# Performance work log

Hardware: AMD Instinct MI355X
Metric: run time of the kernel (lower is better)

The kernel has to match this reference:

```python
"""One inference step of a Hymba-style hybrid streaming encoder (DEPTH layers).

Each layer has one pre-RMSNorm mixer sub-layer. A single combined input projection
produces, from the normalised residual, columns partitioned between two parallel
head groups:
  group A (8 heads x 64): chunked attention over the own chunk + previous 8 chunks
           (CHUNK=64, 576-key band) with a learned per-head bias indexed by clipped
           relative distance (streaming Conformer / U2 style);
  group B (8 heads x 64): forgetting attention (FoX): softmax logits plus
           sum_{s<j<=t} log sigmoid(w_f.x_j + b_f), per-frame causal, no other
           positional encoding, swept in 128-query blocks.
Each group also gets a SiLU gate path of its own width (Mamba-style widening) that
multiplies the group output; both gated outputs are concatenated and sent through
one output projection, added to the residual. A final RMSNorm follows the stack.

Inputs:
  x_prompt      (BATCH, SEQ, D_MODEL)            first frames of new streams (pos 0..SEQ-1)
  x_sample      (DEC_BATCH, DEC_SEQ, D_MODEL)    next frames of running streams (pos PAST_LEN..)
  cache_a_k/v   (DEPTH, DEC_BATCH, LA, H_A, HEAD_DIM)  LA = min(8*CHUNK, PAST_LEN) newest rows
  cache_b_k/v   (DEPTH, DEC_BATCH, PAST_LEN, H_B, HEAD_DIM)
  cache_b_logf  (DEPTH, DEC_BATCH, PAST_LEN, H_B)   per-row, per-head log forget value
  weights: norm_gain (DEPTH,D), w_in (DEPTH,D,D_IN), b_forget (DEPTH,H_B),
           rel_bias (DEPTH,H_A,2*MAX_REL+1), w_out (DEPTH,D_MIX,D), final_gain (D,)
Output tuple:
  (y_prompt (BATCH,SEQ,D), y_sample (DEC_BATCH,DEC_SEQ,D),
   new_a_k_prompt, new_a_v_prompt (DEPTH,BATCH,min(8*CHUNK,SEQ),H_A,HEAD_DIM),
   new_b_k_prompt, new_b_v_prompt (DEPTH,BATCH,SEQ,H_B,HEAD_DIM),
   new_b_logf_prompt (DEPTH,BATCH,SEQ,H_B),
   new_a_k_sample, new_a_v_sample (DEPTH,DEC_BATCH,DEC_SEQ,H_A,HEAD_DIM),
   new_b_k_sample, new_b_v_sample (DEPTH,DEC_BATCH,DEC_SEQ,H_B,HEAD_DIM),
   new_b_logf_sample (DEPTH,DEC_BATCH,DEC_SEQ,H_B))
"""
import jax, jax.numpy as jnp
from jax import lax
import numpy as np


D_MODEL = 1024
BATCH = 32
SEQ = 2048
DEPTH = 1
DEC_BATCH = 8
DEC_SEQ = 32
PAST_LEN = 2048

CHUNK = 64
N_LEFT_CHUNKS = 8
LEFT_WINDOW = N_LEFT_CHUNKS * CHUNK
BAND = LEFT_WINDOW + CHUNK
HEAD_DIM = 64
D_MIX = D_MODEL
D_A = D_MIX // 2
D_B = D_MIX - D_A
H_A = D_A // HEAD_DIM
H_B = D_B // HEAD_DIM
MAX_REL = 128
N_REL = 2 * MAX_REL + 1
Q_BLOCK = 128
RMS_EPS = 1e-6
MASK_VALUE = -1e30
IN_SIZES = [D_A, D_A, D_A, D_A, D_B, D_B, D_B, D_B, H_B]
D_IN = sum(IN_SIZES)
IN_SPLITS = [int(s) for s in np.cumsum(IN_SIZES)[:-1]]


def rmsnorm(x, g):
    xf = x.astype(jnp.float32)
    y = xf * lax.rsqrt(jnp.mean(xf * xf, axis=-1, keepdims=True) + RMS_EPS)
    return (y * g.astype(jnp.float32)).astype(x.dtype)


def project(h, w_in, b_f):
    """Single combined input projection, columns partitioned among the head groups."""
    B, S, _ = h.shape
    z = jnp.einsum('bsd,de->bse', h, w_in)
    qa, ka, va, ga, qb, kb, vb, gb, zf = jnp.split(z, IN_SPLITS, axis=-1)
    heads_a = lambda t: t.reshape(B, S, H_A, HEAD_DIM)
    heads_b = lambda t: t.reshape(B, S, H_B, HEAD_DIM)
    logf = jax.nn.log_sigmoid(zf.astype(jnp.float32) + b_f.astype(jnp.float32))
    return heads_a(qa), heads_a(ka), heads_a(va), ga, heads_b(qb), heads_b(kb), heads_b(vb), gb, logf


def rel_bias_lookup(rel_bias, rel):
    idx = jnp.clip(rel, -MAX_REL, MAX_REL) + MAX_REL
    return rel_bias[:, idx].astype(jnp.float32)


def band_attend(q, k, v, bias, valid):
    s = jnp.einsum('bqhd,bkhd->bhqk', q, k).astype(jnp.float32) * (HEAD_DIM ** -0.5) + bias[None]
    s = jnp.where(valid[None, None], s, MASK_VALUE)
    p = jax.nn.softmax(s, axis=-1)
    return jnp.einsum('bhqk,bkhd->bqhd', p.astype(v.dtype), v)


def forget_attend(q, k, v, cq, ck, valid):
    s = jnp.einsum('bqhd,bkhd->bhqk', q, k).astype(jnp.float32) * (HEAD_DIM ** -0.5)
    s = s + jnp.transpose(cq, (0, 2, 1))[..., :, None] - jnp.transpose(ck, (0, 2, 1))[..., None, :]
    s = jnp.where(valid[None, None], s, MASK_VALUE)
    p = jax.nn.softmax(s, axis=-1)
    return jnp.einsum('bhqk,bkhd->bqhd', p.astype(v.dtype), v)


def chunk_attn_prompt(q, k, v, rel_bias):
    """Group A, no history: each chunk attends to its gathered 9-chunk key band."""
    B, S, H, D = q.shape
    nc = S // CHUNK
    pad = ((0, 0), (LEFT_WINDOW, 0), (0, 0), (0, 0))
    kp = jnp.pad(k, pad)
    vp = jnp.pad(v, pad)
    qc = jnp.swapaxes(q.reshape(B, nc, CHUNK, H, D), 0, 1)
    i = jnp.arange(CHUNK)[:, None]
    j = jnp.arange(BAND)[None, :]
    bias = rel_bias_lookup(rel_bias, i + LEFT_WINDOW - j)

    def one_chunk(args):
        n, qn = args
        kn = lax.dynamic_slice_in_dim(kp, n * CHUNK, BAND, axis=1)
        vn = lax.dynamic_slice_in_dim(vp, n * CHUNK, BAND, axis=1)
        valid = (n * CHUNK - LEFT_WINDOW + j) >= 0
        return band_attend(qn, kn, vn, bias, valid)

    out = lax.map(one_chunk, (jnp.arange(nc), qc))
    return jnp.swapaxes(out, 0, 1).reshape(B, S, H, D)


def chunk_attn_sample(q, k, v, cache_k, cache_v, rel_bias):
    """Group A, new chunk starting at PAST_LEN: reads cached band rows + own chunk."""
    T = q.shape[1]
    L = cache_k.shape[1]
    kc = jnp.concatenate([cache_k.astype(k.dtype), k], axis=1)
    vc = jnp.concatenate([cache_v.astype(v.dtype), v], axis=1)
    rel = jnp.arange(T)[:, None] + L - jnp.arange(L + T)[None, :]
    bias = rel_bias_lookup(rel_bias, rel)
    valid = jnp.ones((T, L + T), dtype=bool)
    return band_attend(q, kc, vc, bias, valid)


def forget_attn_prompt(q, k, v, logf):
    """Group B, no history: per-frame causal FoX attention in 128-query blocks."""
    B, S, H, D = q.shape
    nb = S // Q_BLOCK
    c = jnp.cumsum(logf, axis=1)
    qb = jnp.swapaxes(q.reshape(B, nb, Q_BLOCK, H, D), 0, 1)
    cb = jnp.swapaxes(c.reshape(B, nb, Q_BLOCK, H), 0, 1)
    kpos = jnp.arange(S)

    def one_block(args):
        n, qn, cn = args
        qpos = n * Q_BLOCK + jnp.arange(Q_BLOCK)
        valid = kpos[None, :] <= qpos[:, None]
        return forget_attend(qn, k, v, cn, c, valid)

    out = lax.map(one_block, (jnp.arange(nb), qb, cb))
    return jnp.swapaxes(out, 0, 1).reshape(B, S, H, D)


def forget_attn_sample(q, k, v, logf, cache_k, cache_v, cache_logf):
    """Group B with the full cached past (positions 0..PAST_LEN-1)."""
    T = q.shape[1]
    P = cache_k.shape[1]
    kc = jnp.concatenate([cache_k.astype(k.dtype), k], axis=1)
    vc = jnp.concatenate([cache_v.astype(v.dtype), v], axis=1)
    c = jnp.cumsum(jnp.concatenate([cache_logf.astype(jnp.float32), logf], axis=1), axis=1)
    cq = c[:, P:]
    valid = jnp.arange(P + T)[None, :] <= (P + jnp.arange(T))[:, None]
    return forget_attend(q, kc, vc, cq, c, valid)


def merge_out(oa, ga, ob, gb, w_out):
    B, S = oa.shape[:2]
    ya = oa.reshape(B, S, D_A) * jax.nn.silu(ga)
    yb = ob.reshape(B, S, D_B) * jax.nn.silu(gb)
    return jnp.einsum('bse,ed->bsd', jnp.concatenate([ya, yb], axis=-1), w_out)


def setup_inputs(seed: int = 0) -> dict:
    key = jax.random.key(seed)
    ks = jax.random.split(key, 16)
    la = min(LEFT_WINDOW, PAST_LEN)
    f32 = jnp.float32
    return {
        "x_prompt": jax.random.normal(ks[0], (BATCH, SEQ, D_MODEL), f32),
        "x_sample": jax.random.normal(ks[1], (DEC_BATCH, DEC_SEQ, D_MODEL), f32),
        "cache_a_k": jax.random.normal(ks[2], (DEPTH, DEC_BATCH, la, H_A, HEAD_DIM), f32),
        "cache_a_v": jax.random.normal(ks[3], (DEPTH, DEC_BATCH, la, H_A, HEAD_DIM), f32),
        "cache_b_k": jax.random.normal(ks[4], (DEPTH, DEC_BATCH, PAST_LEN, H_B, HEAD_DIM), f32),
        "cache_b_v": jax.random.normal(ks[5], (DEPTH, DEC_BATCH, PAST_LEN, H_B, HEAD_DIM), f32),
        "cache_b_logf": jax.nn.log_sigmoid(1.0 + 0.5 * jax.random.normal(ks[6], (DEPTH, DEC_BATCH, PAST_LEN, H_B), f32)),
        "norm_gain": 1.0 + 0.01 * jax.random.normal(ks[7], (DEPTH, D_MODEL), f32),
        "w_in": jax.random.normal(ks[8], (DEPTH, D_MODEL, D_IN), f32) * D_MODEL ** -0.5,
        "b_forget": 1.0 + 0.1 * jax.random.normal(ks[9], (DEPTH, H_B), f32),
        "rel_bias": 0.1 * jax.random.normal(ks[10], (DEPTH, H_A, N_REL), f32),
        "w_out": jax.random.normal(ks[11], (DEPTH, D_MIX, D_MODEL), f32) * D_MIX ** -0.5,
        "final_gain": 1.0 + 0.01 * jax.random.normal(ks[12], (D_MODEL,), f32),
    }


def reference(x_prompt, x_sample, cache_a_k, cache_a_v, cache_b_k, cache_b_v, cache_b_logf,
              norm_gain, w_in, b_forget, rel_bias, w_out, final_gain):
    xp = x_prompt
    xs = x_sample
    a_k_p, a_v_p, b_k_p, b_v_p, b_f_p = [], [], [], [], []
    a_k_s, a_v_s, b_k_s, b_v_s, b_f_s = [], [], [], [], []
    keep_a = min(LEFT_WINDOW, xp.shape[1])
    for l in range(DEPTH):
        hp = rmsnorm(xp, norm_gain[l])
        qa, ka, va, ga, qb, kb, vb, gb, logf = project(hp, w_in[l], b_forget[l])
        oa = chunk_attn_prompt(qa, ka, va, rel_bias[l])
        ob = forget_attn_prompt(qb, kb, vb, logf)
        xp = xp + merge_out(oa, ga, ob, gb, w_out[l])
        a_k_p.append(ka[:, -keep_a:])
        a_v_p.append(va[:, -keep_a:])
        b_k_p.append(kb)
        b_v_p.append(vb)
        b_f_p.append(logf)

        hs = rmsnorm(xs, norm_gain[l])
        qa, ka, va, ga, qb, kb, vb, gb, logf = project(hs, w_in[l], b_forget[l])
        oa = chunk_attn_sample(qa, ka, va, cache_a_k[l], cache_a_v[l], rel_bias[l])
        ob = forget_attn_sample(qb, kb, vb, logf, cache_b_k[l], cache_b_v[l], cache_b_logf[l])
        xs = xs + merge_out(oa, ga, ob, gb, w_out[l])
        a_k_s.append(ka)
        a_v_s.append(va)
        b_k_s.append(kb)
        b_v_s.append(vb)
        b_f_s.append(logf)

    y_prompt = rmsnorm(xp, final_gain)
    y_sample = rmsnorm(xs, final_gain)
    return (y_prompt, y_sample,
            jnp.stack(a_k_p), jnp.stack(a_v_p), jnp.stack(b_k_p), jnp.stack(b_v_p), jnp.stack(b_f_p),
            jnp.stack(a_k_s), jnp.stack(a_v_s), jnp.stack(b_k_s), jnp.stack(b_v_s), jnp.stack(b_f_s))
```

## Files before the change

kernel.hip:

```cpp
#include <hip/hip_runtime.h>
#include <hip/hip_cooperative_groups.h>
#include <cstdio>
#include <cstdint>
namespace cg = cooperative_groups;
namespace pg8 {
#define PG8_LAS __attribute__((address_space(3)))
typedef unsigned short bf16_t;
typedef short bf16x8 __attribute__((ext_vector_type(8)));
typedef float f32x4 __attribute__((ext_vector_type(4)));
typedef unsigned u32x4 __attribute__((ext_vector_type(4)));
constexpr int BM = 256, BK = 64, HALF = 128, HTB = HALF * BK * 2  , STAGE_BYTES = 8 * HTB, NXCD = 8, WGM = 8;

__host__ __device__ __forceinline__ int lds_byte(int r, int c) { const int st = (r >> 4) * 2 + (c >> 5), rr = r & 15, cc = c & 31, ob = rr * 64 + cc * 2; return st * 1024 + (ob ^ (((ob >> 9) & 1) << 5)); }
__host__ __device__ __forceinline__ void stage_rc(int b, int& R, int& C) { const int st = b / 1024, sb = b % 1024, swz = sb ^ (((sb >> 9) & 1) << 5); R = (st >> 1) * 16 + swz / 64; C = (st & 1) * 32 + (swz % 64) / 2; }
__host__ __device__ __forceinline__ int perm32(int rho) { const int n = rho >> 4, i = rho & 15; return 8 * (i >> 2) + 4 * n + (i & 3); }

struct Unit { int pm, pn; };
struct Gemm { const bf16_t* A; const bf16_t* Bt; int M, N, K; };

struct StaticOrder {
    int nM, nN, nwg, G, c;
    __host__ __device__ void init(int M, int N, int G_, int c_) { nM = M / BM; nN = N / BM; nwg = nM * nN; G = G_; c = c_; }
    __host__ __device__ bool next(int i, Unit& u) const {
        const long L = (long)i * G + c; if (L >= nwg) return false;
// ... 4 lines not shown
    __device__ __forceinline__ void a_ready(const Unit&) const {}
    __device__ __forceinline__ void done(const Unit&) const {}
};
__device__ __forceinline__ unsigned cvt_pk_bf16(float lo, float hi) { unsigned r; asm volatile("v_cvt_pk_bf16_f32 %0, %1, %2" : "=v"(r) : "v"(lo), "v"(hi)); return r; }
typedef float f32x2 __attribute__((ext_vector_type(2)));
template <class Epi, class Sched, bool ALIGN_EPI = false, bool SP2 = false>
__device__ __forceinline__ void gemm_phase(PG8_LAS unsigned char* lds, const Gemm g, const Sched& S, const Epi& E, const int tid) {
    const int wid = __builtin_amdgcn_readfirstlane(tid >> 6), lane = tid & 63, wr = wid >> 2, wc = wid & 3, fr = lane & 15, fq = lane >> 4;
    const int K = g.K, nt = K / BK;
    unsigned voffA[2], voffB[2];
#pragma unroll
    for (int i = 0; i < 2; ++i) { int R, C; stage_rc(tid * 16 + i * 8192, R, C); const int Rb = Epi::PERM ? ((R & ~31) + perm32(R & 31)) : R;
        voffA[i] = (unsigned)(R * K + C) * 2u; voffB[i] = (unsigned)(Rb * K + C) * 2u; }
    const size_t kstep = (size_t)(BK * 2);
    const size_t hstep = (size_t)HALF * K * 2;
    const size_t tstep = 2 * hstep;
    const unsigned ldsw = (unsigned)wid * 1024u;
    const int aoff = lds_byte(wr * 64 + fr, fq * 8), boff = lds_byte(wc * 32 + fr, fq * 8);
#define PG8_SA(b, h) (((b) * 2 + (h)) * HTB)
#define PG8_SB(b, h) ((4 + (b) * 2 + (h)) * HTB)
#define PG8_STAGE(bufoff, gbase, voff) do { _Pragma("unroll") for (int _i = 0; _i < 2; ++_i) \
        __builtin_amdgcn_global_load_lds((const unsigned*)((const char*)(gbase) + (voff)[_i]), (PG8_LAS unsigned*)(lds + (bufoff) + ldsw + _i * 8192), 16, 0, 0); } while (0)
#define PG8_LDA(dst, b, h) do { _Pragma("unroll") for (int m = 0; m < 4; ++m) _Pragma("unroll") for (int k = 0; k < 2; ++k) dst[m][k] = *(const PG8_LAS bf16x8*)(lds + PG8_SA(b, h) + aoff + m * 2048 + k * 1024); } while (0)
#define PG8_LDB(dst, b, h) do { _Pragma("unroll") for (int n = 0; n < 2; ++n) _Pragma("unroll") for (int k = 0; k < 2; ++k) dst[n][k] = *(const PG8_LAS bf16x8*)(lds + PG8_SB(b, h) + boff + n * 2048 + k * 1024); } while (0)
#define PG8_MMA(ai, bj, At, Bt) do { __builtin_amdgcn_s_setprio(1); _Pragma("unroll") for (int m = 0; m < 4; ++m) _Pragma("unroll") for (int n = 0; n < 2; ++n) _Pragma("unroll") for (int k = 0; k < 2; ++k) \
        acc[ai][bj][m][n] = __builtin_amdgcn_mfma_f32_16x16x32_bf16(Bt[n][k], At[m][k], acc[ai][bj][m][n], 0, 0, 0); __builtin_amdgcn_s_setprio(0); } while (0)
#define PG8_WAIT_V(n) asm volatile("s_waitcnt vmcnt(" #n ")" ::: "memory")
#define PG8_WAIT_L(n) asm volatile("s_waitcnt lgkmcnt(" #n ")" ::: "memory")
#define PG8_BAR __builtin_amdgcn_s_barrier()
#define PG8_SCHED __builtin_amdgcn_sched_barrier(0)
    Unit cur, nxt; int ui = 0;
    if (!S.next(0, cur)) return;
    f32x4 acc[2][2][4][2];
#pragma unroll
    for (int a = 0; a < 2; ++a)
#pragma unroll
        for (int b = 0; b < 2; ++b)
#pragma unroll
            for (int m = 0; m < 4; ++m)
#pragma unroll
                for (int n = 0; n < 2; ++n) acc[a][b][m][n] = (f32x4){0.f, 0.f, 0.f, 0.f};
    bf16x8 At[4][2], B0[2][2], B1[2][2];
    const char* cA = (const char*)g.A + (size_t)cur.pm * tstep; const char* cB = (const char*)g.Bt + (size_t)cur.pn * tstep;
    S.a_ready(cur);
    if constexpr (SP2) {
        PG8_STAGE(PG8_SB(0, 0), cB, voffB); PG8_STAGE(PG8_SB(0, 1), cB + hstep, voffB); PG8_STAGE(PG8_SA(0, 0), cA, voffA); PG8_STAGE(PG8_SA(0, 1), cA + hstep, voffA);
        if (wr == 1) PG8_BAR;
        PG8_WAIT_V(2); PG8_BAR;
        PG8_STAGE(PG8_SB(1, 0), cB + kstep, voffB); PG8_STAGE(PG8_SA(1, 0), cA + kstep, voffA); PG8_STAGE(PG8_SB(1, 1), cB + hstep + kstep, voffB);
        PG8_WAIT_V(6); PG8_BAR;
    } else {
        PG8_STAGE(PG8_SB(0, 0), cB, voffB); PG8_STAGE(PG8_SA(0, 0), cA, voffA); PG8_STAGE(PG8_SB(0, 1), cB + hstep, voffB); PG8_STAGE(PG8_SA(0, 1), cA + hstep, voffA);
        if (wr == 1) PG8_BAR;
        PG8_WAIT_V(4); PG8_BAR;
        PG8_STAGE(PG8_SB(1, 0), cB + kstep, voffB); PG8_STAGE(PG8_SA(1, 0), cA + kstep, voffA); PG8_STAGE(PG8_SB(1, 1), cB + hstep + kstep, voffB);
        PG8_WAIT_V(6); PG8_BAR;
    }
    for (;;) {
        const bool has_next = S.next(ui + 1, nxt);
        const char* nA = has_next ? (const char*)g.A + (size_t)nxt.pm * tstep : cA; const char* nB = has_next ? (const char*)g.Bt + (size_t)nxt.pn * tstep : cB;
        for (int t = 0; t < nt; t += 2) {
            const bool last = (t == nt - 2);
            const char* a1 = cA + (size_t)(t + 1) * kstep;
            const char* a2 = last ? nA : cA + (size_t)(t + 2) * kstep; const char* b2 = last ? nB : cB + (size_t)(t + 2) * kstep;
            const char* a3 = a2 + kstep; const char* b3 = b2 + kstep;
            if (last && has_next) S.a_ready(nxt);
            if constexpr (SP2) {
            PG8_LDB(B0, 0, 0); PG8_LDB(B1, 0, 1); PG8_SCHED; PG8_LDA(At, 0, 0); PG8_STAGE(PG8_SA(1, 1), a1 + hstep, voffA);
            PG8_WAIT_V(8); PG8_WAIT_L(0); PG8_BAR; PG8_MMA(0, 0, At, B0); PG8_MMA(0, 1, At, B1); PG8_BAR; PG8_SCHED;
            PG8_LDA(At, 0, 1); PG8_STAGE(PG8_SB(0, 0), b2, voffB); PG8_STAGE(PG8_SB(0, 1), b2 + hstep, voffB); PG8_STAGE(PG8_SA(0, 0), a2, voffA);
            PG8_WAIT_V(8); PG8_WAIT_L(0); PG8_BAR; PG8_MMA(1, 0, At, B0); PG8_MMA(1, 1, At, B1); PG8_BAR; PG8_SCHED;
            PG8_LDB(B0, 1, 0); PG8_LDB(B1, 1, 1); PG8_SCHED; PG8_LDA(At, 1, 0); PG8_STAGE(PG8_SA(0, 1), a2 + hstep, voffA);
            PG8_WAIT_V(8); PG8_WAIT_L(0); PG8_BAR; PG8_MMA(0, 0, At, B0); PG8_MMA(0, 1, At, B1); PG8_BAR; PG8_SCHED;
            PG8_LDA(At, 1, 1); PG8_STAGE(PG8_SB(1, 0), b3, voffB); PG8_STAGE(PG8_SB(1, 1), b3 + hstep, voffB); PG8_STAGE(PG8_SA(1, 0), a3, voffA);
            PG8_WAIT_V(8); PG8_WAIT_L(0); PG8_BAR; PG8_MMA(1, 0, At, B0); PG8_MMA(1, 1, At, B1); PG8_BAR; PG8_SCHED;
            } else {
            PG8_LDB(B0, 0, 0); PG8_SCHED; PG8_LDA(At, 0, 0); PG8_STAGE(PG8_SA(1, 1), a1 + hstep, voffA);
            PG8_WAIT_L(8); PG8_BAR; PG8_WAIT_L(0); PG8_MMA(0, 0, At, B0); PG8_BAR; PG8_SCHED;
            PG8_LDB(B1, 0, 1); PG8_STAGE(PG8_SB(0, 0), b2, voffB);
            PG8_BAR; PG8_WAIT_L(0); PG8_MMA(0, 1, At, B1); PG8_BAR;
            PG8_LDA(At, 0, 1); PG8_STAGE(PG8_SA(0, 0), a2, voffA);
            PG8_BAR; PG8_WAIT_L(0); PG8_MMA(1, 0, At, B0); PG8_BAR; PG8_SCHED;
            PG8_STAGE(PG8_SB(0, 1), b2 + hstep, voffB);
            PG8_WAIT_V(6); PG8_BAR; PG8_MMA(1, 1, At, B1); PG8_BAR;
            PG8_LDB(B0, 1, 0); PG8_SCHED; PG8_LDA(At, 1, 0); PG8_STAGE(PG8_SA(0, 1), a2 + hstep, voffA);
            PG8_WAIT_L(8); PG8_BAR; PG8_WAIT_L(0); PG8_MMA(0, 0, At, B0); PG8_BAR; PG8_SCHED;
            PG8_LDB(B1, 1, 1); PG8_STAGE(PG8_SB(1, 0), b3, voffB);
            PG8_BAR; PG8_WAIT_L(0); PG8_MMA(0, 1, At, B1); PG8_BAR;
            PG8_LDA(At, 1, 1); PG8_STAGE(PG8_SA(1, 0), a3, voffA);
            PG8_BAR; PG8_WAIT_L(0); PG8_MMA(1, 0, At, B0); PG8_BAR; PG8_SCHED;
            PG8_STAGE(PG8_SB(1, 1), b3 + hstep, voffB);
            PG8_WAIT_V(6); PG8_BAR; PG8_MMA(1, 1, At, B1); PG8_BAR;
            }
        }
        if constexpr (ALIGN_EPI) { if (wr == 0) PG8_BAR; }
        if constexpr (!Epi::AFTER_DRAIN) { E(acc, cur, wr, wc, fr, fq); S.done(cur); }
        if (!has_next) break;
#pragma unroll
        for (int a = 0; a < 2; ++a)
#pragma unroll
            for (int b = 0; b < 2; ++b)
#pragma unroll
                for (int m = 0; m < 4; ++m)
#pragma unroll
                    for (int n = 0; n < 2; ++n) acc[a][b][m][n] = (f32x4){0.f, 0.f, 0.f, 0.f};
        cur = nxt; cA = nA; cB = nB; ++ui;
        if constexpr (ALIGN_EPI) { if (wr == 1) PG8_BAR; }
    }
    PG8_WAIT_V(0);
    if constexpr (!ALIGN_EPI) { if (wr == 0) PG8_BAR; }
    PG8_BAR;
    if constexpr (Epi::AFTER_DRAIN) { E.fused(acc, cur, wr, wc, fr, fq, lds, wid, lane); S.done(cur); }
#undef PG8_SA
#undef PG8_SB
#undef PG8_STAGE
#undef PG8_LDA
#undef PG8_LDB
#undef PG8_MMA
#undef PG8_WAIT_V
#undef PG8_WAIT_L
#undef PG8_BAR
#undef PG8_SCHED
}
}

#define LAS __attribute__((address_space(3)))
typedef unsigned short bf16_t;
typedef short bf16x8 __attribute__((ext_vector_type(8)));
typedef short s16x4 __attribute__((ext_vector_type(4)));
typedef float f32x4 __attribute__((ext_vector_type(4)));
typedef float f32x16 __attribute__((ext_vector_type(16)));
typedef unsigned u32x4 __attribute__((ext_vector_type(4)));
typedef unsigned u32x2 __attribute__((ext_vector_type(2)));

constexpr int DM = 1024, NB = 32, SEQ = 2048, MP = NB * SEQ, NSB = 8, NST = 32, MS = NSB * NST, MT = MP + MS;
constexpr int PAST = 2048, LAC = 512, DIN = 4104, NREL = 257;
constexpr int LAS_LEN = LAC + NST  , LBS_LEN = PAST + NST  ;
constexpr float LOG2E = 1.4426950408889634f, QSCALE = 0.125f * LOG2E, RMS_EPS = 1e-6f;

constexpr size_t O_Y = 0;
constexpr size_t O_AKP = (size_t)MT * 1024;
constexpr size_t O_AVP = O_AKP + (size_t)NB * 512 * 512;
constexpr size_t O_BKP = O_AVP + (size_t)NB * 512 * 512;
constexpr size_t O_BVP = O_BKP + (size_t)MP * 512;
constexpr size_t O_LFP = O_BVP + (size_t)MP * 512;
constexpr size_t O_AKS = O_LFP + (size_t)MP * 8;
constexpr size_t O_AVS = O_AKS + (size_t)MS * 512;
constexpr size_t O_BKS = O_AVS + (size_t)MS * 512;
constexpr size_t O_BVS = O_BKS + (size_t)MS * 512;
constexpr size_t O_LFS = O_BVS + (size_t)MS * 512;
constexpr size_t O_END = O_LFS + (size_t)MS * 8;

constexpr size_t MiB = 1u << 20;
constexpr size_t WS_WIN = 0, WS_WOUT = 8 * MiB, WS_C2P = 10 * MiB, WS_C2S = 12 * MiB, WS_PS = 13 * MiB;
constexpr size_t WS_KAS = 18 * MiB, WS_VAS = 23 * MiB, WS_KBS = 28 * MiB, WS_VBS = 45 * MiB;
constexpr size_t WS_H = 64 * MiB;
constexpr size_t WS_SEG = 200 * MiB, SEG_STRIDE = 66 * MiB;
constexpr size_t WS_END = WS_SEG + 8 * SEG_STRIDE;
static_assert((size_t)33 * 8 * 2048 * 64 * 2 <= SEG_STRIDE && (size_t)MT * 1024 * 2 <= WS_SEG - WS_H && (size_t)MT * 64 <= WS_KAS - WS_PS, "ws map");
static_assert((size_t)NSB * LAS_LEN * 512 * 2 <= 5 * MiB && (size_t)NSB * LBS_LEN * 512 * 2 <= 17 * MiB, "ws map");

constexpr int LDS_BYTES = 147456;

struct Params {
    const float* xp; const float* xs; const float* cak; const float* cav; const float* cbk; const float* cbv; const float* cblf;
    const float* gain; const float* win; const float* bfg; const float* relb; const float* wout; const float* fgain;
    float* out; unsigned char* ws;
};

__device__ __forceinline__ float wave_sum(float v) {
#pragma unroll
    for (int o = 1; o < 64; o <<= 1) v += __shfl_xor(v, o);
    return v;
}
typedef float f32x2_t __attribute__((ext_vector_type(2))); typedef __bf16 bf16x2_t __attribute__((ext_vector_type(2)));
__device__ __forceinline__ unsigned pk2(float lo, float hi) { f32x2_t v = {lo, hi}; bf16x2_t b = __builtin_convertvector(v, bf16x2_t); return __builtin_bit_cast(unsigned, b); }
__device__ __forceinline__ float bf_lo(unsigned w) { return __uint_as_float(w << 16); }
__device__ __forceinline__ float bf_hi(unsigned w) { return __uint_as_float(w & 0xffff0000u); }

struct EpiProj {
    static constexpr bool PERM = true, AFTER_DRAIN = false;
    unsigned char* ws; float* out;
    __device__ __forceinline__ void operator()(const pg8::f32x4 (&acc)[2][2][4][2], const pg8::Unit& u, int wr, int wc, int fr, int fq) const {
        const int seg = u.pn >> 1, kind = seg & 3, grp = seg >> 2;
        const bool smp = (u.pm == MP / 256);
        const bool kv = (kind == 1 || kind == 2);
        const int colw = (u.pn & 1) * 256 + wc * 32 + 8 * fq;
        bf16_t* bbase = (bf16_t*)(ws + WS_SEG + (size_t)seg * SEG_STRIDE);
        int sL = 0, sP = 0;
        if (smp && kv) {
            if (grp == 0) { bbase = (bf16_t*)(ws + (kind == 1 ? WS_KAS : WS_VAS)); sL = LAS_LEN; sP = LAC; }
            else          { bbase = (bf16_t*)(ws + (kind == 1 ? WS_KBS : WS_VBS)); sL = LBS_LEN; sP = PAST; }
        }
        float* fdst = nullptr; unsigned frow0 = 0;
        if (kv) {
            if (smp) { fdst = out + (grp == 0 ? (kind == 1 ? O_AKS : O_AVS) : (kind == 1 ? O_BKS : O_BVS)); }
            else if (grp == 1) { fdst = out + (kind == 1 ? O_BKP : O_BVP); frow0 = (unsigned)u.pm * 256u; }
            else if ((u.pm & 7) >= 6) { fdst = out + (kind == 1 ? O_AKP : O_AVP); frow0 = (unsigned)(u.pm >> 3) * 512u + (unsigned)((u.pm & 7) - 6) * 256u; }
        }
        const int hd0 = (u.pn & 1) * 4 + (wc >> 1), dcol = (wc & 1) * 32 + 8 * fq;
        const unsigned bat = (unsigned)(u.pm >> 3), t0 = (unsigned)(u.pm & 7) * 256u;
#pragma unroll
        for (int ai = 0; ai < 2; ++ai)
#pragma unroll
            for (int m = 0; m < 4; ++m) {
                const int rt = ai * 128 + wr * 64 + m * 16 + fr;
#pragma unroll
                for (int bj = 0; bj < 2; ++bj) {
                    const unsigned head = (unsigned)(hd0 + 2 * bj);
                    const unsigned bidx = sL ? ((((unsigned)(rt >> 5) * 8u + head) * (unsigned)sL + (unsigned)(sP + (rt & 31))) * 64u + (unsigned)dcol)
                                             : (((bat * 8u + head) * 2048u + t0 + (unsigned)rt) * 64u + (unsigned)dcol);
                    pg8::f32x4 v0 = acc[ai][bj][m][0], v1 = acc[ai][bj][m][1];
                    if (fdst) { float* fp = fdst + ((frow0 + (unsigned)rt) * 512u + (unsigned)(colw + bj * 128)); *(pg8::f32x4*)fp = v0; *(pg8::f32x4*)(fp + 4) = v1; }
                    if (kind == 0) { v0 = v0 * QSCALE; v1 = v1 * QSCALE; }
                    else if (kind == 3) {
#pragma unroll
                        for (int e = 0; e < 4; ++e) {
                            v0[e] = v0[e] * __builtin_amdgcn_rcpf(1.0f + __builtin_amdgcn_exp2f(-LOG2E * v0[e]));
                            v1[e] = v1[e] * __builtin_amdgcn_rcpf(1.0f + __builtin_amdgcn_exp2f(-LOG2E * v1[e]));
                        }
                    }
                    pg8::u32x4 w; w.x = pk2(v0[0], v0[1]); w.y = pk2(v0[2], v0[3]); w.z = pk2(v1[0], v1[1]); w.w = pk2(v1[2], v1[3]);
                    *(pg8::u32x4*)(bbase + bidx) = w;
                }
            }
    }
};

struct EpiOut {
    static constexpr bool PERM = true, AFTER_DRAIN = false;
    bf16_t* mo;
    __device__ __forceinline__ void operator()(const pg8::f32x4 (&acc)[2][2][4][2], const pg8::Unit& u, int wr, int wc, int fr, int fq) const {
        const unsigned c0 = (unsigned)(u.pn * 256 + wc * 32 + 8 * fq);
#pragma unroll
        for (int ai = 0; ai < 2; ++ai)
#pragma unroll
            for (int m = 0; m < 4; ++m) {
                const unsigned grow = (unsigned)u.pm * 256u + (unsigned)(ai * 128 + wr * 64 + m * 16 + fr);
#pragma unroll
                for (int bj = 0; bj < 2; ++bj) {
                    const pg8::f32x4 v0 = acc[ai][bj][m][0], v1 = acc[ai][bj][m][1];
                    pg8::u32x4 w; w.x = pk2(v0[0], v0[1]); w.y = pk2(v0[2], v0[3]); w.z = pk2(v1[0], v1[1]); w.w = pk2(v1[2], v1[3]);
                    *(pg8::u32x4*)(mo + (grow * 1024u + c0 + (unsigned)(bj * 128))) = w;
                }
            }
    }
};

template <class F>
__device__ __forceinline__ void mini_gemm64(const bf16_t* __restrict__ A, const bf16_t* __restrict__ Bt, int wave, int lane, F&& epi) {
    const int fr = lane & 15, fq = lane >> 4;
    const bf16_t* ap = A + (size_t)(16 * (wave >> 1) + fr) * 1024 + 8 * fq;
    const bf16_t* b0 = Bt + (size_t)(32 * (wave & 1) + fr) * 1024 + 8 * fq;
    const bf16_t* b1 = b0 + 16 * 1024;
    f32x4 acc0 = {0.f, 0.f, 0.f, 0.f}, acc1 = {0.f, 0.f, 0.f, 0.f};
#pragma unroll 8
    for (int ks = 0; ks < 32; ++ks) {
        const bf16x8 a = *(const bf16x8*)(ap + ks * 32), x0 = *(const bf16x8*)(b0 + ks * 32), x1 = *(const bf16x8*)(b1 + ks * 32);
        acc0 = __builtin_amdgcn_mfma_f32_16x16x32_bf16(x0, a, acc0, 0, 0, 0);
        acc1 = __builtin_amdgcn_mfma_f32_16x16x32_bf16(x1, a, acc1, 0, 0, 0);
    }
    const int row = 16 * (wave >> 1) + fr, col = 32 * (wave & 1) + 4 * fq;
    epi(row, col, acc0); epi(row, col + 16, acc1);
}

__device__ __forceinline__ void p0_transpose_item(const float* W, int ldw, int ncols, int K, bf16_t* WT, LAS float* scr, int item, int lane) {
    const int nblk = ncols / 32, kb = item / nblk, nb = item % nblk, k0 = 64 * kb, n0 = 32 * nb;
#pragma unroll 8
    for (int i = 0; i < 32; ++i) { const int kk = 2 * i + (lane >> 5); scr[kk * 33 + (lane & 31)] = W[(size_t)(k0 + kk) * ldw + n0 + (lane & 31)]; }
    asm volatile("s_waitcnt lgkmcnt(0)" ::: "memory");
    const int c = lane & 7;
#pragma unroll
    for (int j = 0; j < 4; ++j) { const int n = (lane >> 3) + 8 * j; const LAS float* s = scr + (8 * c) * 33 + n;
        u32x4 o; o.x = pk2(s[0 * 33], s[1 * 33]); o.y = pk2(s[2 * 33], s[3 * 33]); o.z = pk2(s[4 * 33], s[5 * 33]); o.w = pk2(s[6 * 33], s[7 * 33]);
        *(u32x4*)(WT + (size_t)(n0 + n) * K + k0 + 8 * c) = o; }
    asm volatile("s_waitcnt lgkmcnt(0)" ::: "memory");
}

__device__ __forceinline__ void conv_chunk(const float* src, bf16_t* dst, int c, int pshift, int L) {
    const int row = c >> 6, col8 = c & 63, b = row >> pshift, pos = row & ((1 << pshift) - 1);
    const f32x4 a = *(const f32x4*)(src + (size_t)c * 8), d = *(const f32x4*)(src + (size_t)c * 8 + 4);
    u32x4 o; o.x = pk2(a[0], a[1]); o.y = pk2(a[2], a[3]); o.z = pk2(d[0], d[1]); o.w = pk2(d[2], d[3]);
    *(u32x4*)(dst + (((size_t)(b * 8 + (col8 >> 3)) * L + pos) * 64 + (col8 & 7) * 8)) = o;
}

__device__ __forceinline__ void phase0(const Params& P, LAS unsigned char* lds, int tid, int lane, int wave) {
    const int G = gridDim.x, gw = blockIdx.x * 8 + wave, NGW = G * 8;
    bf16_t* Win_t = (bf16_t*)(P.ws + WS_WIN); bf16_t* Wout_t = (bf16_t*)(P.ws + WS_WOUT); bf16_t* H = (bf16_t*)(P.ws + WS_H);
    LAS float* wfL = (LAS float*)(lds + 69632);
    for (int i = tid; i < 1024 * 8; i += 512) wfL[i] = P.win[(size_t)(i >> 3) * DIN + 4096 + (i & 7)];
    LAS float* scr = (LAS float*)(lds + wave * 8704);
    for (int it = gw; it < 2048 + 512; it += NGW) {
        if (it < 2048) p0_transpose_item(P.win, DIN, 4096, 1024, Win_t, scr, it, lane);
        else p0_transpose_item(P.wout, 1024, 1024, 1024, Wout_t, scr, it - 2048, lane);
    }
    __syncthreads();
    f32x4 g4[4];
#pragma unroll
    for (int j = 0; j < 4; ++j) g4[j] = *(const f32x4*)(P.gain + 4 * lane + 256 * j);
    const float bfv = P.bfg[lane & 7];
    for (int m = gw; m < MT; m += NGW) {
        const float* xrow = (m < MP) ? P.xp + (size_t)m * 1024 : P.xs + (size_t)(m - MP) * 1024;
        f32x4 v[4]; float ss = 0.f;
#pragma unroll
        for (int j = 0; j < 4; ++j) { v[j] = *(const f32x4*)(xrow + 4 * lane + 256 * j); ss += (v[j][0] * v[j][0] + v[j][1] * v[j][1]) + (v[j][2] * v[j][2] + v[j][3] * v[j][3]); }
        ss = wave_sum(ss);
        const float rstd = 1.0f / sqrtf(ss * (1.0f / 1024.0f) + RMS_EPS);
// ... 271 lines not shown
        LAS unsigned char* buf = ring + s0;
        if (t >= t_lo && t < t_hi)
            step64<MODE>(S, qf, t, qpos0, t == t_hi - 1, t == t_lo, cq, cfar, tab, buf, (unsigned)(unsigned long)(buf + 8192) + vl, r32, hi);
        if (more) asm volatile("s_waitcnt vmcnt(2) lgkmcnt(0)\n\ts_barrier" ::: "memory");
        else      asm volatile("s_waitcnt vmcnt(0) lgkmcnt(0)\n\ts_barrier" ::: "memory");
        const int sn = s0; s0 = s1; s1 = s2; s2 = sn;
    }
    finish(S, Yrow, Grow, ring + 49152 + w * 8704, lane);
}

template <int MODE>
__device__ __forceinline__ void split_unit(const bf16_t* __restrict__ Qrow, const bf16_t* __restrict__ Kb, const bf16_t* __restrict__ Vb, int kb0, int kb1, int kdiag, int qpos0,
                                           const LAS float* tab, bf16_t* Yrow, const bf16_t* __restrict__ Grow, LAS unsigned char* stage0, int wave, int lane) {
    asm volatile("" : "+v"(lane));
    const int r32 = lane & 31, hi = lane >> 5;
    LAS unsigned char* st = stage0 + wave * 8704;
    bf16x8 qf[4];
#pragma unroll
    for (int d0 = 0; d0 < 4; ++d0) qf[d0] = *(const bf16x8*)(Qrow + r32 * 64 + d0 * 16 + hi * 8);
    const int skey = lane >> 3, sch = lane & 7;
    const int kwA = skey * 128 + ((sch ^ (skey >> 1)) << 4), kwB = skey * 128 + ((sch ^ ((skey >> 1) + 4)) << 4);
    const int vw0 = 4096 + (sch >> 2) * 512 + skey * 64 + (sch & 3) * 16;
    const bf16_t* kg = Kb + lane * 8;
    const bf16_t* vg = Vb + lane * 8;
    const unsigned vaddr = (unsigned)(unsigned long)(st + 4096) + v_lane_off(lane);
    u32x4 kr[4], vr[4];
#pragma unroll
    for (int i = 0; i < 4; ++i) { kr[i] = *(const u32x4*)(kg + (size_t)(kb0 * 32 + 8 * i) * 64); vr[i] = *(const u32x4*)(vg + (size_t)(kb0 * 32 + 8 * i) * 64); }
    const float cq = (MODE == 1) ? tab[qpos0 + r32] : 0.f;
    const float cfar = (MODE == 0) ? tab[256] : 0.f;
    St S; st_init(S);
    asm volatile("" :: "v"(qf[0]), "v"(qf[1]), "v"(qf[2]), "v"(qf[3]));
    for (int kb = kb0; kb < kb1; ++kb) {
#pragma unroll
        for (int i = 0; i < 4; ++i) { *(LAS u32x4*)(st + ((i & 1) ? kwB : kwA) + i * 1024) = kr[i]; *(LAS u32x4*)(st + vw0 + i * 1024) = vr[i]; }
        if (kb + 1 < kb1) {
#pragma unroll
            for (int i = 0; i < 4; ++i) { kr[i] = *(const u32x4*)(kg + (size_t)((kb + 1) * 32 + 8 * i) * 64); vr[i] = *(const u32x4*)(vg + (size_t)((kb + 1) * 32 + 8 * i) * 64); }
        }
        step<MODE>(S, qf, kb, qpos0, kb == kdiag, kb == kb0, cq, cfar, tab, st, vaddr, r32, hi);
    }
    LAS float* part = (LAS float*)st;
    const float lt = xhalf_sum(S.l);
    part[0 * 64 + lane] = S.m; part[1 * 64 + lane] = lt;
#pragma unroll
    for (int r = 0; r < 16; ++r) { part[(2 + r) * 64 + lane] = S.o0[r]; part[(18 + r) * 64 + lane] = S.o1[r]; }
    __syncthreads();
    {
        const int db = wave & 1, g = wave >> 1;
        float mw[8]; float M = -3.0e38f;
#pragma unroll
        for (int w = 0; w < 8; ++w) { mw[w] = ((const LAS float*)(stage0 + w * 8704))[lane]; M = fmaxf(M, mw[w]); }
        float L = 0.f, a0 = 0.f, a1 = 0.f, a2 = 0.f, a3 = 0.f;
#pragma unroll
        for (int w = 0; w < 8; ++w) {
            const LAS float* pw = (const LAS float*)(stage0 + w * 8704);
            const float sc = __builtin_amdgcn_exp2f(mw[w] - M);
            L += sc * pw[64 + lane];
            const int base = (2 + 16 * db + 4 * g) * 64 + lane;
            a0 += sc * pw[base]; a1 += sc * pw[base + 64]; a2 += sc * pw[base + 128]; a3 += sc * pw[base + 192];
        }
        const float inv = 1.0f / L;
        const int d = 32 * db + 8 * g + 4 * hi;
        const u32x2 gw2 = *(const u32x2*)(Grow + r32 * 64 + d);
        u32x2 wv; wv.x = pk2(a0 * inv * bf_lo(gw2.x), a1 * inv * bf_hi(gw2.x)); wv.y = pk2(a2 * inv * bf_lo(gw2.y), a3 * inv * bf_hi(gw2.y));
        *(u32x2*)(Yrow + (size_t)r32 * 1024 + d) = wv;
    }
    __syncthreads();
}
}

__device__ __forceinline__ void phase2(const Params& P, LAS unsigned char* lds, int tid, int lane, int wave) {
    LAS float* c2p = (LAS float*)(lds);
    LAS float* c2s = (LAS float*)(lds + 8192);
    LAS float* rb2 = (LAS float*)(lds + 8192 + 8448);
    LAS unsigned char* work = lds + 18432;
    for (int vb = blockIdx.x; vb < 256; vb += gridDim.x) {
        const int b = vb >> 3, h = vb & 7;
        __syncthreads();
        {
            const float* C2P = (const float*)(P.ws + WS_C2P); const float* C2S = (const float*)(P.ws + WS_C2S);
            for (int i = tid; i < 2048; i += 512) c2p[i] = C2P[(size_t)vb * 2048 + i];
            if (vb < 64) for (int i = tid; i < LBS_LEN; i += 512) c2s[i] = C2S[(size_t)vb * LBS_LEN + i];
            for (int i = tid; i < NREL; i += 512) rb2[i] = P.relb[h * NREL + i] * LOG2E;
        }
        __syncthreads();
        if (vb < 128) {
            const int mode = vb < 64, bs = (vb & 63) >> 3;
            const size_t qrow = (size_t)MP + bs * NST;
            const int L = mode ? LBS_LEN : LAS_LEN, nb = L / 32;
            const size_t kvo = (size_t)(bs * 8 + h) * L * 64;
            const size_t qgo = ((size_t)(32 * 8 + h) * 2048 + bs * NST) * 64;
            const int kb0 = (wave * nb) >> 3, kb1 = ((wave + 1) * nb) >> 3;
            const bf16_t* Qrow = (const bf16_t*)(P.ws + WS_SEG + (size_t)(mode ? 4 : 0) * SEG_STRIDE) + qgo;
            const bf16_t* Grow = (const bf16_t*)(P.ws + WS_SEG + (size_t)(mode ? 7 : 3) * SEG_STRIDE) + qgo;
            bf16_t* Yrow = (bf16_t*)(P.ws + WS_H) + qrow * 1024 + (mode ? 512 : 0) + h * 64;
            if (mode) att::split_unit<1>(Qrow, (const bf16_t*)(P.ws + WS_KBS) + kvo, (const bf16_t*)(P.ws + WS_VBS) + kvo, kb0, kb1, nb - 1, PAST, c2s, Yrow, Grow, work, wave, lane);
            else      att::split_unit<0>(Qrow, (const bf16_t*)(P.ws + WS_KAS) + kvo, (const bf16_t*)(P.ws + WS_VAS) + kvo, kb0, kb1, -1, LAC, rb2, Yrow, Grow, work, wave, lane);
        }
        for (int it = 0; it < 16; ++it) {
            const int mode = it < 8, u = it & 7;
            const int hc = 8 * u + wave;
            const size_t qrow = (size_t)b * SEQ + hc * 32;
            const size_t ho = (size_t)(b * 8 + h) * 2048 * 64;
            const bf16_t* Qrow = (const bf16_t*)(P.ws + WS_SEG + (size_t)(mode ? 4 : 0) * SEG_STRIDE) + ho + (size_t)hc * 32 * 64;
            const bf16_t* Grow = (const bf16_t*)(P.ws + WS_SEG + (size_t)(mode ? 7 : 3) * SEG_STRIDE) + ho + (size_t)hc * 32 * 64;
            const bf16_t* Kb = (const bf16_t*)(P.ws + WS_SEG + (size_t)(mode ? 5 : 1) * SEG_STRIDE) + ho;
            const bf16_t* Vb = (const bf16_t*)(P.ws + WS_SEG + (size_t)(mode ? 6 : 2) * SEG_STRIDE) + ho;
            bf16_t* Yrow = (bf16_t*)(P.ws + WS_H) + qrow * 1024 + (mode ? 512 : 0) + h * 64;
            if (mode) {
                att::super_unit<1>(Qrow, Kb, Vb, 0, 4 * u + 4, 0, (hc >> 1) + 1, hc * 32, c2p, Yrow, Grow, work, tid, lane);
            } else {
                const int n = hc >> 1, lo = (n - 8) < 0 ? 0 : (n - 8), t0 = (4 * u - 8) < 0 ? 0 : (4 * u - 8);
                att::super_unit<0>(Qrow, Kb, Vb, t0, 4 * u + 4, lo, n + 1, hc * 32, rb2, Yrow, Grow, work, tid, lane);
            }
        }
    }
}

__device__ __forceinline__ void phase4(const Params& P, int lane, int wave) {
    const int gw = blockIdx.x * 8 + wave, NGW = gridDim.x * 8;
    const bf16_t* mo = (const bf16_t*)(P.ws + WS_SEG);
    f32x4 g4[4];
#pragma unroll
    for (int j = 0; j < 4; ++j) g4[j] = *(const f32x4*)(P.fgain + 4 * lane + 256 * j);
    f32x4 v[4]; u32x2 mv[4];
    int m = gw;
    if (m < MT) {
        const float* xrow = (m < MP) ? P.xp + (size_t)m * 1024 : P.xs + (size_t)(m - MP) * 1024;
#pragma unroll
        for (int j = 0; j < 4; ++j) { v[j] = *(const f32x4*)(xrow + 4 * lane + 256 * j); mv[j] = *(const u32x2*)(mo + (size_t)m * 1024 + 4 * lane + 256 * j); }
    }
    for (; m < MT; m += NGW) {
        f32x4 r[4]; float ss = 0.f;
#pragma unroll
        for (int j = 0; j < 4; ++j) {
            r[j][0] = v[j][0] + bf_lo(mv[j].x); r[j][1] = v[j][1] + bf_hi(mv[j].x); r[j][2] = v[j][2] + bf_lo(mv[j].y); r[j][3] = v[j][3] + bf_hi(mv[j].y);
            ss += (r[j][0] * r[j][0] + r[j][1] * r[j][1]) + (r[j][2] * r[j][2] + r[j][3] * r[j][3]);
        }
        const int mn = m + NGW;
        if (mn < MT) {
            const float* xrow = (mn < MP) ? P.xp + (size_t)mn * 1024 : P.xs + (size_t)(mn - MP) * 1024;
#pragma unroll
            for (int j = 0; j < 4; ++j) { v[j] = *(const f32x4*)(xrow + 4 * lane + 256 * j); mv[j] = *(const u32x2*)(mo + (size_t)mn * 1024 + 4 * lane + 256 * j); }
        }
        ss = wave_sum(ss);
        const float rstd = 1.0f / sqrtf(ss * (1.0f / 1024.0f) + RMS_EPS);
        float* row = P.out + (size_t)m * 1024;
#pragma unroll
        for (int j = 0; j < 4; ++j) *(f32x4*)(row + 4 * lane + 256 * j) = r[j] * rstd * g4[j];
    }
}

#define LOAD_PARAMS() const Params& P = Parg
__device__ __forceinline__ int my_tid() { int t = (int)threadIdx.x; asm volatile("" : "+v"(t)); return t; }
#define MY_TID() my_tid()
__global__ void __launch_bounds__(512, 2) hymba_fwd(Params Parg) {
    extern __shared__ __attribute__((aligned(16))) unsigned char lds_raw[];
    LAS unsigned char* lds = (LAS unsigned char*)lds_raw;
    cg::grid_group grid = cg::this_grid();
    const int wave = __builtin_amdgcn_readfirstlane((int)threadIdx.x >> 6);

    {   LOAD_PARAMS(); const int tid = MY_TID();
        phase0(P, lds, tid, tid & 63, wave); }
    grid.sync();

    {
        LOAD_PARAMS(); const int tid = MY_TID();
        LAS float* red = (LAS float*)(lds);
        for (int u = blockIdx.x; u < 256; u += gridDim.x) {
            const int b = u >> 3, h = u & 7;
            const float* src = P.out + O_LFP + ((size_t)b * SEQ) * 8 + h;
            block_cumsum<4>(SEQ, [&](int t) { return src[(size_t)t * 8]; }, (float*)(P.ws + WS_C2P) + (size_t)u * 2048, red, tid);
        }
        for (int u = blockIdx.x; u < 64; u += gridDim.x) {
            const int b = u >> 3, h = u & 7;
            const float* src0 = P.cblf + ((size_t)b * PAST) * 8 + h;
            const float* src1 = P.out + O_LFS + ((size_t)b * NST) * 8 + h;
            block_cumsum<5>(LBS_LEN, [&](int t) { return t < PAST ? src0[(size_t)t * 8] : src1[(size_t)(t - PAST) * 8]; }, (float*)(P.ws + WS_C2S) + (size_t)u * LBS_LEN, red, tid);
        }
        for (int c = blockIdx.x; c < 256; c += gridDim.x) {
            const int rg = c & 3, cg = c >> 2, seg = cg >> 3, head = cg & 7, kind = seg & 3, grp = seg >> 2;
            const bool kv = (kind == 1 || kind == 2);
            bf16_t* bdst; int L, Pn;
            if (kv) { bdst = (bf16_t*)(P.ws + (grp == 0 ? (kind == 1 ? WS_KAS : WS_VAS) : (kind == 1 ? WS_KBS : WS_VBS))); L = grp == 0 ? LAS_LEN : LBS_LEN; Pn = grp == 0 ? LAC : PAST; }
            else    { bdst = (bf16_t*)(P.ws + WS_SEG + (size_t)seg * SEG_STRIDE); L = 0; Pn = 0; }
            float* fdst = kv ? P.out + (grp == 0 ? (kind == 1 ? O_AKS : O_AVS) : (kind == 1 ? O_BKS : O_BVS)) : nullptr;
            mini_gemm64((const bf16_t*)(P.ws + WS_H) + (size_t)(MP + rg * 64) * 1024, (const bf16_t*)(P.ws + WS_WIN) + (size_t)cg * 64 * 1024, wave, tid & 63,
                [&](int row, int col, f32x4 v) {
                    const int r = rg * 64 + row;
                    if (fdst) *(f32x4*)(fdst + (size_t)r * 512 + head * 64 + col) = v;
                    if (kind == 0) v = v * QSCALE;
                    else if (kind == 3) {
#pragma unroll
                        for (int e = 0; e < 4; ++e) v[e] = v[e] * __builtin_amdgcn_rcpf(1.0f + __builtin_amdgcn_exp2f(-LOG2E * v[e]));
                    }
                    const size_t bidx = kv ? (((size_t)((r >> 5) * 8 + head) * L + Pn + (r & 31)) * 64 + col) : (((size_t)(32 * 8 + head) * 2048 + r) * 64 + col);
                    u32x2 w; w.x = pk2(v[0], v[1]); w.y = pk2(v[2], v[3]);
                    *(u32x2*)(bdst + bidx) = w;
                });
        }
        pg8::Gemm g{(const bf16_t*)(P.ws + WS_H), (const bf16_t*)(P.ws + WS_WIN), MP, 4096, 1024};
        pg8::StaticOrder S; S.init(MP, 4096, (int)gridDim.x, (int)blockIdx.x);
        EpiProj E{P.ws, P.out};
        pg8::gemm_phase<EpiProj, pg8::StaticOrder, true, true>(lds, g, S, E, tid);
    }
    grid.sync();

    {   LOAD_PARAMS(); const int tid = MY_TID();
        phase2(P, lds, tid, tid & 63, wave); }
    grid.sync();

    {
        LOAD_PARAMS(); const int tid = MY_TID();
        for (int c = blockIdx.x; c < 64; c += gridDim.x) {
            const int rg = c & 3, cg = c >> 2;
            bf16_t* mo = (bf16_t*)(P.ws + WS_SEG);
            mini_gemm64((const bf16_t*)(P.ws + WS_H) + (size_t)(MP + rg * 64) * 1024, (const bf16_t*)(P.ws + WS_WOUT) + (size_t)cg * 64 * 1024, wave, tid & 63,
                [&](int row, int col, f32x4 v) {
                    u32x2 w; w.x = pk2(v[0], v[1]); w.y = pk2(v[2], v[3]);
                    *(u32x2*)(mo + (size_t)(MP + rg * 64 + row) * 1024 + cg * 64 + col) = w;
                });
        }
        pg8::Gemm g{(const bf16_t*)(P.ws + WS_H), (const bf16_t*)(P.ws + WS_WOUT), MP, 1024, 1024};
        pg8::StaticOrder S; S.init(MP, 1024, (int)gridDim.x, (int)blockIdx.x);
        EpiOut E{(bf16_t*)(P.ws + WS_SEG)};
        pg8::gemm_phase<EpiOut, pg8::StaticOrder, true, true>(lds, g, S, E, tid);
    }
    grid.sync();

    {   LOAD_PARAMS(); const int tid = MY_TID();
        phase4(P, (int)__builtin_amdgcn_mbcnt_hi(~0u, __builtin_amdgcn_mbcnt_lo(~0u, 0u)), wave); }
}

extern "C" void kernel_launch(void* const* d_in, const int* in_sizes, int n_in, void* d_out, int out_size, void* d_ws, size_t ws_size, hipStream_t stream) {
    static int grid = 0;
    if (grid == 0) {
        if (n_in != 13 || in_sizes[0] != MP * 1024 || (size_t)out_size != O_END || ws_size < WS_END) {
            fprintf(stderr, "kernel_launch: shape mismatch: n_in %d in0 %d out %d (want %zu) ws %zu (want %zu)\n", n_in, n_in > 0 ? in_sizes[0] : -1, out_size, (size_t)O_END, ws_size, (size_t)WS_END);
            grid = -1; return;
        }
        int dev = 0, cus = 0, per_cu = 0;
        hipGetDevice(&dev);
        hipDeviceGetAttribute(&cus, hipDeviceAttributeMultiprocessorCount, dev);
        hipFuncSetAttribute((const void*)hymba_fwd, hipFuncAttributeMaxDynamicSharedMemorySize, LDS_BYTES);
        hipOccupancyMaxActiveBlocksPerMultiprocessor(&per_cu, (const void*)hymba_fwd, 512, LDS_BYTES);
        if (per_cu < 1 || cus < 1) { fprintf(stderr, "kernel_launch: occupancy query gave %d blocks/CU on %d CUs\n", per_cu, cus); grid = -1; return; }
        grid = cus * per_cu;
        if (grid > 256) grid = 256;
    }
    if (grid < 0) return;
    Params p{};
    p.xp = (const float*)d_in[0]; p.xs = (const float*)d_in[1]; p.cak = (const float*)d_in[2]; p.cav = (const float*)d_in[3]; p.cbk = (const float*)d_in[4]; p.cbv = (const float*)d_in[5];
    p.cblf = (const float*)d_in[6]; p.gain = (const float*)d_in[7]; p.win = (const float*)d_in[8]; p.bfg = (const float*)d_in[9]; p.relb = (const float*)d_in[10]; p.wout = (const float*)d_in[11];
    p.fgain = (const float*)d_in[12]; p.out = (float*)d_out; p.ws = (unsigned char*)d_ws;
    void* args[] = {&p};
    hipError_t e = hipLaunchCooperativeKernel((const void*)hymba_fwd, dim3(grid), dim3(512), args, LDS_BYTES, stream);
    if (e != hipSuccess) fprintf(stderr, "cooperative launch failed: %s (grid %d)\n", hipGetErrorString(e), grid);
}
```

Before: 1.447 ms.

## Replace cooperative grid syncs with hierarchical per-XCD atomic barrier

Swaps the four cg grid.sync calls for a custom two-level barrier. Blocks first arrive on a per-XCD counter, and one leader per XCD then joins a top-level counter, with the per-XCD group sizes discovered at runtime via atomic counts. The aim is to reduce cross-die atomic traffic and the barrier latency between phases. It adds a memset of the barrier words before each launch, a spin timeout escape that could silently break correctness if it fires, and a dependence on the XCC_ID hardware register.

```diff
diff --git a/kernel.hip b/kernel.hip
--- a/kernel.hip
+++ b/kernel.hip
@@ -180,7 +180,7 @@
 constexpr size_t O_END = O_LFS + (size_t)MS * 8;
 
 constexpr size_t MiB = 1u << 20;
-constexpr size_t WS_WIN = 0, WS_WOUT = 8 * MiB, WS_C2P = 10 * MiB, WS_C2S = 12 * MiB, WS_PS = 13 * MiB;
+constexpr size_t WS_WIN = 0, WS_WOUT = 8 * MiB, WS_C2P = 10 * MiB, WS_C2S = 12 * MiB, WS_PS = 13 * MiB, WS_BAR = 13 * MiB, BAR_BYTES = 16384;
 constexpr size_t WS_KAS = 18 * MiB, WS_VAS = 23 * MiB, WS_KBS = 28 * MiB, WS_VBS = 45 * MiB;
 constexpr size_t WS_H = 64 * MiB;
 constexpr size_t WS_SEG = 200 * MiB, SEG_STRIDE = 66 * MiB;
@@ -758,6 +758,74 @@
     }
 }
 
+#define XB_TMO      128
+#define XB_XCNT(j)  (256  + 64 * (j))
+#define XB_XSUB(j)  (1280 + 64 * (j))
+#define XB_XGEN(j)  (2304 + 64 * (j))
+#define XB_TOP      3328
+#define XB_TOPGEN   3392
+#define XCD_BAR_WORDS 3456
+#define XB_SPIN_CAP (1u << 18)
+
+__device__ __forceinline__ unsigned xb_ld(unsigned* p)              { return __hip_atomic_load(p, __ATOMIC_RELAXED, __HIP_MEMORY_SCOPE_AGENT); }
+__device__ __forceinline__ unsigned xb_add(unsigned* p, unsigned v) { return __hip_atomic_fetch_add(p, v, __ATOMIC_RELAXED, __HIP_MEMORY_SCOPE_AGENT); }
+__device__ __forceinline__ unsigned xb_xcc_id() { return (unsigned)__builtin_amdgcn_s_getreg((3 << 11) | 20) & 0xFu; }
+#define XB_SPIN(cond, bar) do { unsigned _sp = 0; while (cond) { __builtin_amdgcn_s_sleep(1); \
+    if ((++_sp & 255u) == 0u) { if (xb_ld(&(bar)[XB_TMO])) break; if (_sp > XB_SPIN_CAP) { atomicAdd(&(bar)[XB_TMO], 1u); break; } } } } while (0)
+
+struct XcdBarrier {
+    unsigned* bar; unsigned x;
+    volatile LAS unsigned* st;
+};
+
+__device__ __forceinline__ XcdBarrier xcd_barrier_post(unsigned* bar, volatile LAS unsigned* st) {
+    XcdBarrier b; b.bar = bar; b.x = xb_xcc_id(); b.st = st;
+    if (threadIdx.x == 0) (void)xb_add(&bar[XB_XCNT(b.x)], 1u);
+    return b;
+}
+__device__ __forceinline__ void xcd_barrier_complete(unsigned* bar, unsigned x, unsigned& nloc, unsigned& nx) {
+    const unsigned G = gridDim.x * gridDim.y * gridDim.z;
+    unsigned sum, cnt, mine, sp = 0u;
+    for (;;) {
+        sum = 0u; cnt = 0u; mine = 0u;
+#pragma unroll
+        for (unsigned j = 0; j < 16; ++j) { const unsigned c = xb_ld(&bar[XB_XCNT(j)]); sum += c; cnt += (c > 0u) ? 1u : 0u; mine = (j == x) ? c : mine; }
+        if (sum == G) break;
+        __builtin_amdgcn_s_sleep(1);
+        if ((++sp & 255u) == 0u) { if (xb_ld(&bar[XB_TMO])) break; if (sp > XB_SPIN_CAP) { atomicAdd(&bar[XB_TMO], 1u); break; } }
+    }
+    nloc = mine > 0u ? mine : 1u; nx = cnt > 0u ? cnt : 1u;
+}
+
+__device__ __forceinline__ void xcd_barrier(const XcdBarrier& b) {
+    asm volatile("s_waitcnt vmcnt(0)" ::: "memory");
+    __syncthreads();
+    if (threadIdx.x == 0) {
+        unsigned* bar = b.bar;
+        __builtin_amdgcn_s_waitcnt(0);
+        unsigned nloc = b.st[0], nx = b.st[1];
+        if (nloc == 0u) { xcd_barrier_complete(bar, b.x, nloc, nx); b.st[0] = nloc; b.st[1] = nx; }
+        const unsigned old = xb_add(&bar[XB_XSUB(b.x)], 1u);
+        const unsigned gen = old / nloc;
+        if (old + 1u == (gen + 1u) * nloc) {
+            __builtin_amdgcn_fence(__ATOMIC_RELEASE, "agent");
+            asm volatile("s_waitcnt vmcnt(0)" ::: "memory");
+            const unsigned og = xb_add(&bar[XB_TOP], 1u);
+            const unsigned tg = og / nx;
+            if (og + 1u == (tg + 1u) * nx) xb_add(&bar[XB_TOPGEN], 1u);
+            else XB_SPIN(xb_ld(&bar[XB_TOPGEN]) == tg, bar);
+            __builtin_amdgcn_fence(__ATOMIC_ACQUIRE, "agent");
+            xb_add(&bar[XB_XGEN(b.x)], 1u);
+            asm volatile("s_waitcnt vmcnt(0)" ::: "memory");
+        } else {
+            XB_SPIN(xb_ld(&bar[XB_XGEN(b.x)]) == gen, bar);
+            __builtin_amdgcn_fence(__ATOMIC_ACQUIRE, "agent");
+            asm volatile("s_waitcnt vmcnt(0)" ::: "memory");
+        }
+    }
+    __syncthreads();
+}
+
 #define LOAD_PARAMS() const Params& P = Parg
 __device__ __forceinline__ int my_tid() { int t = (int)threadIdx.x; asm volatile("" : "+v"(t)); return t; }
 #define MY_TID() my_tid()
@@ -766,10 +834,15 @@
     LAS unsigned char* lds = (LAS unsigned char*)lds_raw;
     cg::grid_group grid = cg::this_grid();
     const int wave = __builtin_amdgcn_readfirstlane((int)threadIdx.x >> 6);
+    volatile LAS unsigned* bst = (volatile LAS unsigned*)(lds + LDS_BYTES - 64);
+    if (threadIdx.x < 2) bst[threadIdx.x] = 0u;
+    __syncthreads();
+    const XcdBarrier xbar = xcd_barrier_post((unsigned*)(Parg.ws + WS_BAR), bst);
 
     {   LOAD_PARAMS(); const int tid = MY_TID();
         phase0(P, lds, tid, tid & 63, wave); }
-    grid.sync();
+    if (Parg.ws == nullptr) grid.sync();
+    xcd_barrier(xbar);
 
     {
         LOAD_PARAMS(); const int tid = MY_TID();
@@ -811,11 +884,11 @@
         EpiProj E{P.ws, P.out};
         pg8::gemm_phase<EpiProj, pg8::StaticOrder, true, true>(lds, g, S, E, tid);
     }
-    grid.sync();
+    xcd_barrier(xbar);
 
     {   LOAD_PARAMS(); const int tid = MY_TID();
         phase2(P, lds, tid, tid & 63, wave); }
-    grid.sync();
+    xcd_barrier(xbar);
 
     {
         LOAD_PARAMS(); const int tid = MY_TID();
@@ -833,7 +906,7 @@
         EpiOut E{(bf16_t*)(P.ws + WS_SEG)};
         pg8::gemm_phase<EpiOut, pg8::StaticOrder, true, true>(lds, g, S, E, tid);
     }
-    grid.sync();
+    xcd_barrier(xbar);
 
     {   LOAD_PARAMS(); const int tid = MY_TID();
         phase4(P, (int)__builtin_amdgcn_mbcnt_hi(~0u, __builtin_amdgcn_mbcnt_lo(~0u, 0u)), wave); }
@@ -860,6 +933,7 @@
     p.xp = (const float*)d_in[0]; p.xs = (const float*)d_in[1]; p.cak = (const float*)d_in[2]; p.cav = (const float*)d_in[3]; p.cbk = (const float*)d_in[4]; p.cbv = (const float*)d_in[5];
     p.cblf = (const float*)d_in[6]; p.gain = (const float*)d_in[7]; p.win = (const float*)d_in[8]; p.bfg = (const float*)d_in[9]; p.relb = (const float*)d_in[10]; p.wout = (const float*)d_in[11];
     p.fgain = (const float*)d_in[12]; p.out = (float*)d_out; p.ws = (unsigned char*)d_ws;
+    if (hipMemsetAsync((unsigned char*)d_ws + WS_BAR, 0, BAR_BYTES, stream) != hipSuccess) { fprintf(stderr, "kernel_launch: memset of the barrier words failed\n"); return; }
     void* args[] = {&p};
     hipError_t e = hipLaunchCooperativeKernel((const void*)hymba_fwd, dim3(grid), dim3(512), args, LDS_BYTES, stream);
     if (e != hipSuccess) fprintf(stderr, "cooperative launch failed: %s (grid %d)\n", hipGetErrorString(e), grid);
```

Result: faster. 1.372 ms (-5.2%).
